# Kernel optimization log

Measured on AMD Instinct MI355X. Metric: run time of the kernel, lower is better.

Reference implementation:

```python
import math, functools
import jax, jax.numpy as jnp
from jax import lax
import numpy as np

D_MODEL = 4096
BATCH = 2
SEQ = 4096
DEPTH = 2
DEC_BATCH = 8
DEC_SEQ = 2048

N_META = 16
GRID_W = 64
MIX_WIDTH = D_MODEL
GROUP_WIDTH = MIX_WIDTH // 4
D_FF = 4 * D_MODEL
EPS = 1e-6
CHUNK = 128

SSD_HEAD_DIM = 64
SSD_HEADS = GROUP_WIDTH // SSD_HEAD_DIM
SSD_GROUPS = 2
SSD_HPG = SSD_HEADS // SSD_GROUPS
SSD_STATE = 128
SSD_CONV_W = 5
D_INNER = GROUP_WIDTH
SSD_CONV_DIM = D_INNER + 2 * SSD_GROUPS * SSD_STATE
SSD_COLS = D_INNER + SSD_CONV_DIM + 2 * SSD_HEADS

SWA_HEAD_DIM = 128
SWA_HEADS = GROUP_WIDTH // SWA_HEAD_DIM
SWA_KV_HEADS = 2
SWA_WINDOW = 128
SWA_BLOCK = 128
SWA_COLS = (SWA_HEADS + 2 * SWA_KV_HEADS) * SWA_HEAD_DIM

NA_HEAD_DIM = 64
NA_HEADS = GROUP_WIDTH // NA_HEAD_DIM
NA_KH = 8
NA_KW = 16
NA_COLS = 3 * NA_HEADS * NA_HEAD_DIM

RET_HEADS = 8
RET_V_DIM = GROUP_WIDTH // RET_HEADS
RET_K_DIM = RET_V_DIM // 2
RET_COLS = 2 * RET_HEADS * RET_K_DIM + 2 * GROUP_WIDTH

IN_COLS = SSD_COLS + SWA_COLS + NA_COLS + RET_COLS


def rms_norm(x, w):
    xf = x.astype(jnp.float32)
    y = xf * lax.rsqrt(jnp.mean(xf * xf, axis=-1, keepdims=True) + EPS)
    return (y * w.astype(jnp.float32)).astype(x.dtype)


def chunk_decay_scan(q, k, v, log_a, include_diag):
    b, p = q.shape[:2]
    nc = p // CHUNK
    qc = q.reshape(b, nc, CHUNK, *q.shape[2:])
    kc = k.reshape(b, nc, CHUNK, *k.shape[2:])
    vc = v.reshape(b, nc, CHUNK, *v.shape[2:])
    acum = jnp.cumsum(log_a.astype(jnp.float32).reshape(b, nc, CHUNK, *log_a.shape[2:]), axis=2)
    mask = np.tril(np.ones((CHUNK, CHUNK), dtype=bool), k=0 if include_diag else -1)
    seg = jnp.where(mask[None, None, :, :, None, None],
                    acum[:, :, :, None] - acum[:, :, None, :], -jnp.inf)
    scores = jnp.einsum('bclgn,bcsgn->bclsg', qc, kc)
    y_intra = jnp.einsum('bclsgh,bcsghp->bclghp', scores[..., None] * jnp.exp(seg), vc)
    to_end = jnp.exp(acum[:, :, -1:] - acum)
    states = jnp.einsum('bcsgn,bcsghp->bcghnp', kc, vc * to_end[..., None])
    chunk_decay = jnp.exp(acum[:, :, -1])

    def step(carry, inp):
        st, dec = inp
        return carry * dec[..., None, None] + st, carry

    _, prev = lax.scan(step, jnp.zeros_like(states[:, 0]),
                       (jnp.swapaxes(states, 0, 1), jnp.swapaxes(chunk_decay, 0, 1)))
    prev = jnp.swapaxes(prev, 0, 1)
    y_inter = jnp.einsum('bclgn,bcghnp->bclghp', qc, prev) * jnp.exp(acum)[..., None]
    return (y_intra + y_inter).reshape(v.shape).astype(v.dtype)


def bidir_decay_scan(q, k, v_f, v_b, la_f, la_b):
    pad = CHUNK - N_META

    def front(a):
        return jnp.pad(a, [(0, 0), (pad, 0)] + [(0, 0)] * (a.ndim - 2))

    def rev(a):
        return jnp.flip(a, axis=1)

    qp, kp = front(q), front(k)
    fwd = chunk_decay_scan(qp, kp, front(v_f), front(la_f), True)
    bwd = rev(chunk_decay_scan(rev(qp), rev(kp), rev(front(v_b)), rev(front(la_b)), False))
    return (fwd + bwd)[:, pad:]


def centred_depthwise_conv(x, w, b):
    half = (SSD_CONV_W - 1) // 2
    y = lax.conv_general_dilated(x, w[:, None, :].astype(x.dtype), window_strides=(1,),
                                 padding=[(half, half)], dimension_numbers=('NWC', 'WIO', 'NWC'),
                                 feature_group_count=x.shape[-1])
    return y + b.astype(x.dtype)


def ssd_mixer(p, conv_w, conv_b, dt_bias, a_log, d_skip, norm_w):
    bsz, L = p.shape[:2]
    z, xbc, dt = jnp.split(p, [D_INNER, D_INNER + SSD_CONV_DIM], axis=-1)
    xbc = jax.nn.silu(centred_depthwise_conv(xbc, conv_w, conv_b))
    xs, bm, cm = jnp.split(xbc, [D_INNER, D_INNER + SSD_GROUPS * SSD_STATE], axis=-1)
    xs = xs.reshape(bsz, L, SSD_GROUPS, SSD_HPG, SSD_HEAD_DIM)
    bm = bm.reshape(bsz, L, SSD_GROUPS, SSD_STATE)
    cm = cm.reshape(bsz, L, SSD_GROUPS, SSD_STATE)
    dt = jax.nn.softplus(dt.astype(jnp.float32) + dt_bias.reshape(-1).astype(jnp.float32))
    dt = dt.reshape(bsz, L, 2, SSD_GROUPS, SSD_HPG)
    la = dt * (-jnp.exp(a_log.astype(jnp.float32))).reshape(2, SSD_GROUPS, SSD_HPG)
    v = xs[:, :, None] * dt[..., None]
    y = bidir_decay_scan(cm, bm, v[:, :, 0], v[:, :, 1], la[:, :, 0], la[:, :, 1])
    y = y + xs * d_skip.reshape(SSD_GROUPS, SSD_HPG, 1)
    y = y.reshape(bsz, L, D_INNER).astype(jnp.float32) * jax.nn.silu(z.astype(jnp.float32))
    yg = y.reshape(bsz, L, SSD_GROUPS, D_INNER // SSD_GROUPS)
    yg = yg * lax.rsqrt(jnp.mean(yg * yg, axis=-1, keepdims=True) + EPS)
    return (yg.reshape(bsz, L, D_INNER) * norm_w.astype(jnp.float32)).astype(p.dtype)


def alibi_slopes(n):
    return (2.0 ** (-8.0 * np.arange(1, n + 1) / n)).astype(np.float32)


def swa_mixer(p, sink):
    bsz, L = p.shape[:2]
    t = L - N_META
    g, r, dh, blk = SWA_KV_HEADS, SWA_HEADS // SWA_KV_HEADS, SWA_HEAD_DIM, SWA_BLOCK
    nb = t // blk
    scale = dh ** -0.5
    q, k, v = jnp.split(p, [SWA_HEADS * dh, (SWA_HEADS + g) * dh], axis=-1)
    q = q.reshape(bsz, L, g, r, dh)
    k = k.reshape(bsz, L, g, dh)
    v = v.reshape(bsz, L, g, dh)
    qm, qr = q[:, :N_META], q[:, N_META:]
    km, kr = k[:, :N_META], k[:, N_META:]
    vm, vr = v[:, :N_META], v[:, N_META:]
    slopes = alibi_slopes(SWA_HEADS).reshape(g, r)
    sink = sink.astype(jnp.float32).reshape(g, r)

    qb = qr.reshape(bsz, nb, blk, g, r, dh)

    def band(a):
        ap = jnp.pad(a, ((0, 0), (blk, blk), (0, 0), (0, 0)))
        return jnp.concatenate([ap[:, j * blk: j * blk + t].reshape(bsz, nb, blk, g, dh) for j in range(3)], axis=2)

    kb, vb = band(kr), band(vr)
    rel = np.arange(3 * blk)[None, :] - blk - np.arange(blk)[:, None]
    dist = np.abs(rel).astype(np.float32)
    key_pos = np.arange(nb)[:, None] * blk - blk + np.arange(3 * blk)[None, :]
    valid = (np.abs(rel) <= SWA_WINDOW)[None] & ((key_pos >= 0) & (key_pos < t))[:, None, :]
    s_band = (jnp.einsum('bnqgrd,bnkgd->bngrqk', qb, kb).astype(jnp.float32) * scale
              - slopes[:, :, None, None] * dist)
    s_band = jnp.where(valid[None, :, None, None], s_band, -jnp.inf)
    s_meta = jnp.einsum('bnqgrd,bmgd->bngrqm', qb, km).astype(jnp.float32) * scale
    s_sink = jnp.broadcast_to(sink[None, None, :, :, None, None], s_meta.shape[:-1] + (1,))
    probs = jax.nn.softmax(jnp.concatenate([s_band, s_meta, s_sink], axis=-1), axis=-1)
    o_real = (jnp.einsum('bngrqk,bnkgd->bnqgrd', probs[..., :3 * blk], vb)
              + jnp.einsum('bngrqm,bmgd->bnqgrd', probs[..., 3 * blk:3 * blk + N_META], vm))
    o_real = o_real.reshape(bsz, t, SWA_HEADS * dh)

    k0, v0 = kr[:, :blk], vr[:, :blk]
    mdist = N_META + np.arange(blk)[None, :] - np.arange(N_META)[:, None]
    sm_real = (jnp.einsum('bqgrd,bkgd->bgrqk', qm, k0).astype(jnp.float32) * scale
               - slopes[:, :, None, None] * mdist.astype(np.float32))
    sm_real = jnp.where((mdist <= SWA_WINDOW)[None, None, None], sm_real, -jnp.inf)
    sm_meta = jnp.einsum('bqgrd,bmgd->bgrqm', qm, km).astype(jnp.float32) * scale
    sm_sink = jnp.broadcast_to(sink[None, :, :, None, None], sm_meta.shape[:-1] + (1,))
    pm = jax.nn.softmax(jnp.concatenate([sm_real, sm_meta, sm_sink], axis=-1), axis=-1)
    o_meta = (jnp.einsum('bgrqk,bkgd->bqgrd', pm[..., :blk], v0)
              + jnp.einsum('bgrqm,bmgd->bqgrd', pm[..., blk:blk + N_META], vm))
    o_meta = o_meta.reshape(bsz, N_META, SWA_HEADS * dh)
    return jnp.concatenate([o_meta, o_real], axis=1).astype(p.dtype)


def na_mixer(p, rpb):
    bsz, L = p.shape[:2]
    t = L - N_META
    h, dh = NA_HEADS, NA_HEAD_DIM
    rows = t // GRID_W
    kh = min(NA_KH, rows)
    scale = dh ** -0.5
    q, k, v = [a.reshape(bsz, L, h, dh) for a in jnp.split(p, 3, axis=-1)]
    qm, km, vm = q[:, :N_META], k[:, :N_META], v[:, :N_META]
    qg = q[:, N_META:].reshape(bsz, rows, GRID_W, h, dh)
    kg = k[:, N_META:].reshape(bsz, rows, GRID_W, h, dh)
    vg = v[:, N_META:].reshape(bsz, rows, GRID_W, h, dh)
    col_start = np.clip(np.arange(GRID_W) - NA_KW // 2, 0, GRID_W - NA_KW)
    col_idx = col_start[:, None] + np.arange(NA_KW)[None, :]
    col_off = col_idx - np.arange(GRID_W)[:, None] + NA_KW - 1
    rpb = rpb.astype(jnp.float32)

    def row_block(r):
        q_r = lax.dynamic_index_in_dim(qg, r, axis=1, keepdims=False)
        r0 = jnp.clip(r - kh // 2, 0, rows - kh)
        k_sel = lax.dynamic_slice_in_dim(kg, r0, kh, axis=1)[:, :, col_idx]
        v_sel = lax.dynamic_slice_in_dim(vg, r0, kh, axis=1)[:, :, col_idx]
        s = jnp.einsum('bchd,bkcwhd->bhckw', q_r, k_sel).astype(jnp.float32) * scale
        row_off = r0 + jnp.arange(kh) - r + NA_KH - 1
        bias = rpb[:, row_off[:, None, None], col_off[None, :, :]]
        s = s + jnp.transpose(bias, (0, 2, 1, 3))[None]
        s_m = jnp.einsum('bchd,bmhd->bhcm', q_r, km).astype(jnp.float32) * scale
        probs = jax.nn.softmax(jnp.concatenate([s.reshape(bsz, h, GRID_W, kh * NA_KW), s_m], axis=-1), axis=-1)
        pw = probs[..., :kh * NA_KW].reshape(bsz, h, GRID_W, kh, NA_KW)
        o = (jnp.einsum('bhckw,bkcwhd->bchd', pw, v_sel)
             + jnp.einsum('bhcm,bmhd->bchd', probs[..., kh * NA_KW:], vm))
        return o.astype(p.dtype)

    o_real = lax.map(row_block, jnp.arange(rows))
    o_real = jnp.moveaxis(o_real, 0, 1).reshape(bsz, t, h * dh)

    kw0 = kg[:, :kh, :NA_KW].reshape(bsz, kh * NA_KW, h, dh)
    vw0 = vg[:, :kh, :NA_KW].reshape(bsz, kh * NA_KW, h, dh)
    s_w = jnp.einsum('bqhd,bkhd->bhqk', qm, kw0).astype(jnp.float32) * scale
    s_mm = jnp.einsum('bqhd,bmhd->bhqm', qm, km).astype(jnp.float32) * scale
    pm = jax.nn.softmax(jnp.concatenate([s_w, s_mm], axis=-1), axis=-1)
    o_meta = (jnp.einsum('bhqk,bkhd->bqhd', pm[..., :kh * NA_KW], vw0)
              + jnp.einsum('bhqm,bmhd->bqhd', pm[..., kh * NA_KW:], vm))
    o_meta = o_meta.reshape(bsz, N_META, h * dh)
    return jnp.concatenate([o_meta, o_real], axis=1).astype(p.dtype)

# ... rest of the reference not shown
```

## Files before the change

### kernel.hip

```cpp
#include <hip/hip_runtime.h>
#include <cstdio>
#include <cstdint>

#ifndef N_LAUNCH_MODE
#define N_LAUNCH_MODE 1
#endif

constexpr int D = 4096, FF = 16384;
constexpr int NREAL = 24576, NSEQ = 10, NMETA = 16, MP = 24832;
constexpr int META0 = NREAL;
constexpr int NTOK = NREAL + NSEQ * NMETA;
constexpr int IN_N = 10496, P_LD = 10240;
constexpr int IN_SRC = 10272;
constexpr int PC_Z = 0, PC_XBC = 1024, PC_SWA = 2560, PC_NA = 4096, PC_RET = 7168;
constexpr float EPS = 1e-6f;

constexpr size_t MiB = 1u << 20;
constexpr size_t WS_CTL = 0, CTL_ZERO_BYTES = 65536;
constexpr size_t SZ_WIN = (size_t)IN_N * D * 2, SZ_WOUT = (size_t)D * D * 2, SZ_WUP = (size_t)FF * D * 2, SZ_WDN = (size_t)D * FF * 2;
constexpr size_t WS_WIN = 8 * MiB;
constexpr size_t WS_WOUT = WS_WIN + 2 * SZ_WIN;
constexpr size_t WS_WUP = WS_WOUT + 2 * SZ_WOUT;
constexpr size_t WS_WDN = WS_WUP + 2 * SZ_WUP;
constexpr size_t WS_HM = WS_WDN + 2 * SZ_WDN;
// ... 603 lines not shown

constexpr int XPITCH = 144;
constexpr int SA_BIMG = 0, SA_XP = 73728, SA_DEC = 110592;
constexpr int SC_CIMG = 0, SC_BIMG = 36864, SC_XP = 73728, SC_DEC = 110592, SC_XCH = 126976;
static_assert(SC_XCH + 4096 <= RING_BYTES, "scan LDS map");

constexpr int NHS = 24;

__device__ __forceinline__ float wave_incl_scan(float v, int lane) {
#pragma unroll
    for (int o = 1; o < 64; o <<= 1) { const float u = __shfl_up(v, o); if (lane >= o) v += u; }
    return v;
}
constexpr float LOG2E_G = 1.4426950408889634f;
__device__ __forceinline__ void decay_setup(LAS float* dec, float laf0, float laf1, float lab0, float lab1, float dtf0, float dtf1, float dtb0, float dtb1, int lane, float& cfe, float& cbe) {
    laf0 *= LOG2E_G; laf1 *= LOG2E_G; lab0 *= LOG2E_G; lab1 *= LOG2E_G;
    float f0 = wave_incl_scan(laf0, lane), f1 = wave_incl_scan(laf1, lane);
    const float ft = __shfl(f0, 63); f1 += ft;
    float b0 = wave_incl_scan(lab0, lane), b1 = wave_incl_scan(lab1, lane);
    const float bt = __shfl(b0, 63); b1 += bt;
    cfe = __shfl(f1, 63); cbe = __shfl(b1, 63);
    dec[lane] = f0; dec[64 + lane] = f1;
    dec[128 + lane] = b0 - lab0; dec[192 + lane] = b1 - lab1;
    dec[256 + lane] = __log2f(dtf0) - f0; dec[320 + lane] = __log2f(dtf1) - f1;
    dec[384 + lane] = (b0 - lab0) + __log2f(dtb0); dec[448 + lane] = (b1 - lab1) + __log2f(dtb1);
    LDS_WAIT();
}
struct DecRaw { float laf0, laf1, lab0, lab1, dtf0, dtf1, dtb0, dtb1; };
template <bool SSD>
__device__ __forceinline__ DecRaw decay_raw(const Frame& F, KArgs& a, int layer, int s, int c, int h, int lane) {
    const int r0 = chunk_row(s, c, lane), r1 = chunk_row(s, c, 64 + lane);
    DecRaw d{0.f, 0.f, 0.f, 0.f, 0.f, 0.f, 0.f, 0.f};
    if (SSD) {
        const float* DTL = (const float*)(F.ws + WS_DTL);
        if (r0 >= 0) { const float* p = DTL + (size_t)r0 * 64; d.dtf0 = p[h]; d.dtb0 = p[16 + h]; d.laf0 = p[32 + h]; d.lab0 = p[48 + h]; }
        if (r1 >= 0) { const float* p = DTL + (size_t)r1 * 64; d.dtf1 = p[h]; d.dtb1 = p[16 + h]; d.laf1 = p[32 + h]; d.lab1 = p[48 + h]; }
    } else {
        const float x0 = a.in[13][layer * 16 + h], x1 = a.in[13][layer * 16 + 8 + h];
        const float lgf = fminf(x0, 0.f) - log1pf(__expf(-fabsf(x0))), lgb = fminf(x1, 0.f) - log1pf(__expf(-fabsf(x1)));
        if (r0 >= 0) { d.laf0 = lgf; d.lab0 = lgb; d.dtf0 = 0.125f; d.dtb0 = 0.125f; }
        if (r1 >= 0) { d.laf1 = lgf; d.lab1 = lgb; d.dtf1 = 0.125f; d.dtb1 = 0.125f; }
    }
    return d;
}
template <bool SSD>
__device__ __forceinline__ void decay_load(const Frame& F, KArgs& a, int layer, int s, int c, int h, int lane, LAS float* dec, float& cfe, float& cbe) {
    const DecRaw d = decay_raw<SSD>(F, a, layer, s, c, h, lane);
    decay_setup(dec, d.laf0, d.laf1, d.lab0, d.lab1, d.dtf0, d.dtf1, d.dtb0, d.dtb1, lane, cfe, cbe);
}
template <int NROWS, int PPR>
__device__ __forceinline__ void stage_rows_ld(v4u (&v)[NROWS * PPR / NTHREADS], const bf16* src, int ld, int col0, int s, int c, int t0, int tid) {
    static_assert((NROWS * PPR) % NTHREADS == 0, "stage_rows");
#pragma unroll
    for (int q = 0; q < NROWS * PPR / NTHREADS; ++q) { const int idx = tid + q * NTHREADS, r = idx / PPR, pc = idx % PPR;
        if (c != 0) v[q] = *(const v4u*)(src + (size_t)(seq_start(s) + (c - 1) * 128 + t0 + r) * ld + col0 + pc * 8);
        else { const int row = chunk_row(s, c, t0 + r); v[q] = row >= 0 ? *(const v4u*)(src + (size_t)row * ld + col0 + pc * 8) : (v4u){0u, 0u, 0u, 0u}; } }
}
template <int NROWS, int PPR>
__device__ __forceinline__ void stage_rows_st(const v4u (&v)[NROWS * PPR / NTHREADS], LAS unsigned char* dst, int pitchB, int tid) {
#pragma unroll
    for (int q = 0; q < NROWS * PPR / NTHREADS; ++q) { const int idx = tid + q * NTHREADS, r = idx / PPR, pc = idx % PPR; *(LAS v4u*)(dst + r * pitchB + pc * 16) = v[q]; }
}
template <int NROWS, int PPR>
__device__ __forceinline__ void stage_rows(LAS unsigned char* dst, int pitchB, const bf16* src, int ld, int col0, int s, int c, int t0, int tid) {
    v4u v[NROWS * PPR / NTHREADS]; stage_rows_ld<NROWS, PPR>(v, src, ld, col0, s, c, t0, tid); stage_rows_st<NROWS, PPR>(v, dst, pitchB, tid);
}
template <bool FAST = false>
__device__ __forceinline__ void xblock_load(v4u (&xr)[4], const bf16* src, int ld, int col0, int s, int c, int sb, int lane) {
    if (FAST && c != 0) {
        const bf16* base = src + (size_t)(seq_start(s) + (c - 1) * 128 + sb * 32) * ld + col0;
#pragma unroll
        for (int q = 0; q < 4; ++q) { const unsigned off = (unsigned)(((lane >> 3) + 8 * q) * ld + (lane & 7) * 8) * 2u; xr[q] = *(const v4u*)((const unsigned char*)base + off); }
        return;
    }
#pragma unroll
    for (int q = 0; q < 4; ++q) { const int idx = lane + 64 * q, r = idx >> 3, pc = idx & 7; const int row = chunk_row(s, c, sb * 32 + r);
        xr[q] = row >= 0 ? *(const v4u*)(src + (size_t)row * ld + col0 + pc * 8) : (v4u){0u, 0u, 0u, 0u}; }
}
__device__ __forceinline__ void xblock_store(const v4u (&xr)[4], LAS unsigned char* xp, int lane) {
#pragma unroll
    for (int q = 0; q < 4; ++q) { const int idx = lane + 64 * q, r = idx >> 3, pc = idx & 7; *(LAS v4u*)(xp + r * XPITCH + pc * 16) = xr[q]; }
}

template <int NK>
__device__ __forceinline__ void scanA_job(const LAS unsigned char* bimg, LAS unsigned char* xp, const LAS float* dec, float cfe,
                                          const bf16* xsrc, int xld, int xcol0, int s, int c, bf16* locf, bf16* locb, int lane, const v4u (&xr0)[4]) {
    constexpr int NKP2 = (NK + 8) * 2, NPASS = NK / 64;
    const int g = lane >> 4, i = lane & 15;
#pragma unroll 1
    for (int np = 0; np < NPASS; ++np) {
        f32x4 Lf[4][4], Lb[4][4];
#pragma unroll
        for (int pt = 0; pt < 4; ++pt)
#pragma unroll
            for (int nt = 0; nt < 4; ++nt) { Lf[pt][nt] = (f32x4){0.f, 0.f, 0.f, 0.f}; Lb[pt][nt] = (f32x4){0.f, 0.f, 0.f, 0.f}; }
        v4u xr[4];
        if (np == 0) {
#pragma unroll
            for (int q = 0; q < 4; ++q) xr[q] = xr0[q]; } else xblock_load(xr, xsrc, xld, xcol0, s, c, 0, lane);
#pragma unroll 1
        for (int sb = 0; sb < 4; ++sb) {
            xblock_store(xr, xp, lane);
            if (sb < 3) xblock_load(xr, xsrc, xld, xcol0, s, c, sb + 1, lane);
            float wf[8], wb[8];
            { const LAS float* d = dec + sb * 32 + 8 * g;
              const f32x4 a0 = *(const LAS f32x4*)(d + 256), a1 = *(const LAS f32x4*)(d + 260), b0 = *(const LAS f32x4*)(d + 384), b1 = *(const LAS f32x4*)(d + 388);
#pragma unroll
              for (int j = 0; j < 4; ++j) { wf[j] = __builtin_amdgcn_exp2f(cfe + a0[j]); wf[4 + j] = __builtin_amdgcn_exp2f(cfe + a1[j]); wb[j] = __builtin_amdgcn_exp2f(b0[j]); wb[4 + j] = __builtin_amdgcn_exp2f(b1[j]); } }
            LDS_WAIT();
            bf16x8 xaf[4], xab[4];
#pragma unroll
            for (int pt = 0; pt < 4; ++pt) {
                const LAS unsigned char* ap = xp + (8 * g + (i >> 2)) * XPITCH + (16 * pt + 4 * (i & 3)) * 2;
                const bf16x8 raw = cat4(lds_tr(ap), lds_tr(ap + 4 * XPITCH));
                float x[8]; unpack8(__builtin_bit_cast(v4u, raw), x);
                float xf[8], xb[8];
#pragma unroll
                for (int j = 0; j < 8; ++j) { xf[j] = x[j] * wf[j]; xb[j] = x[j] * wb[j]; }
                xaf[pt] = pack8(xf); xab[pt] = pack8(xb);
            }
#pragma unroll
            for (int nt = 0; nt < 4; ++nt) {
                const LAS unsigned char* bp = bimg + (sb * 32 + 8 * g + (i >> 2)) * NKP2 + (np * 64 + 16 * nt + 4 * (i & 3)) * 2;
                const bf16x8 bb = cat4(lds_tr(bp), lds_tr(bp + 4 * NKP2));
#pragma unroll
                for (int pt = 0; pt < 4; ++pt) { Lf[pt][nt] = mfma16(xaf[pt], bb, Lf[pt][nt]); Lb[pt][nt] = mfma16(xab[pt], bb, Lb[pt][nt]); }
            }
// ... 50 lines not shown
            __syncthreads();
            bf16* lf = LOC + ((size_t)(cid * NHS + 16 + h) * 2) * 8192 + vh * 64 * 64;
            int lz = F.lane; asm volatile("" : "+v"(lz));
            scanA_job<64>(F.lds + SA_BIMG + hd * 18432, xp, dec, cfe, P, P_LD, PC_RET + 1024 + h * 128 + vh * 64, s, c, lf, lf + 8192, lz, xr0);
            if (F.lane == 0 && vh == 0) { CDEC[(cid * NHS + 16 + h) * 2] = __builtin_amdgcn_exp2f(cfe); CDEC[(cid * NHS + 16 + h) * 2 + 1] = __builtin_amdgcn_exp2f(cbe); }
        }
        }
    DYN_LOOP_END(q)
    __syncthreads();
}

__device__ __forceinline__ void p_scanB(const Frame& F, KArgs& a) {
    const bf16* LOC = (const bf16*)(F.ws + WS_LOC);
    const float* CDEC = (const float*)(F.ws + WS_CDEC);
    bf16* SIN = (bf16*)(F.ws + WS_SIN);
    for (int it = blockIdx.x; it < 960; it += F.G) {
        const int sl = it & 1, dir = (it >> 1) & 1, hs = (it >> 2) % NHS, s = (it >> 2) / NHS;
        const int nch = s < 2 ? 33 : 17, cb = s < 2 ? s * 33 : 66 + (s - 2) * 17;
        const int e = sl * 4096 + F.tid * 8;
        v4u lv[33]; float dv[33];
#pragma unroll
        for (int k = 0; k < 33; ++k) { const int kk = k < nch ? k : nch - 1; const int c = dir == 0 ? kk : nch - 1 - kk; const size_t o = ((size_t)((cb + c) * NHS + hs) * 2 + dir) * 8192 + e;
            lv[k] = *(const v4u*)(LOC + o); dv[k] = CDEC[((cb + c) * NHS + hs) * 2 + dir]; }
        float run[8];
#pragma unroll
        for (int j = 0; j < 8; ++j) run[j] = 0.f;
#pragma unroll
        for (int k = 0; k < 33; ++k) {
            if (k < nch) { const int c = dir == 0 ? k : nch - 1 - k; const size_t o = ((size_t)((cb + c) * NHS + hs) * 2 + dir) * 8192 + e;
                v4u w; w.x = pk2(run[0], run[1]); w.y = pk2(run[2], run[3]); w.z = pk2(run[4], run[5]); w.w = pk2(run[6], run[7]);
                *(v4u*)(SIN + o) = w;
                float l[8]; unpack8(lv[k], l);
#pragma unroll
                for (int j = 0; j < 8; ++j) run[j] = run[j] * dv[k] + l[j]; }
        }
    }
}

template <int NK>
__device__ __forceinline__ void scanC_job(f32x4 (&y)[4][4], const LAS unsigned char* cimg, const LAS unsigned char* bimg, LAS unsigned char* xp, const LAS float* dec, float cbe,
                                          const bf16* xsrc, int xld, int xcol0, int s, int c, int lbase, float dskip, const bf16* sinf, const bf16* sinb, int lane, const v4u (&xr0)[4]) {
    constexpr int NKP2 = (NK + 8) * 2, KS = NK / 32;
    const int g = lane >> 4, i = lane & 15;
#pragma unroll
    for (int lt = 0; lt < 4; ++lt)
#pragma unroll
        for (int pt = 0; pt < 4; ++pt) y[lt][pt] = (f32x4){0.f, 0.f, 0.f, 0.f};
    v4u xr[4];
#pragma unroll
    for (int q = 0; q < 4; ++q) xr[q] = xr0[q];
#pragma unroll 1
    for (int sb = 0; sb < 4; ++sb) {
        xblock_store(xr, xp, lane);
        if (sb < 3) xblock_load<true>(xr, xsrc, xld, xcol0, s, c, sb + 1, lane);
        const LAS float* d = dec + sb * 32 + 4 * g;
        const f32x4 A0 = *(const LAS f32x4*)(d + 256), A1 = *(const LAS f32x4*)(d + 272), B0 = *(const LAS f32x4*)(d + 384), B1 = *(const LAS f32x4*)(d + 400);
        LDS_WAIT();
        bf16x8 xf[4];
#pragma unroll
        for (int pt = 0; pt < 4; ++pt) { const LAS unsigned char* ap = xp + (4 * g + (i >> 2)) * XPITCH + (16 * pt + 4 * (i & 3)) * 2; xf[pt] = cat4(lds_tr(ap), lds_tr(ap + 16 * XPITCH)); }
#pragma unroll
        for (int lt = 0; lt < 4; ++lt) {
            const int l = lbase + 16 * lt + i;
            const float cfl = dec[l], ebl = dec[128 + l];
            f32x4 t0 = (f32x4){0.f, 0.f, 0.f, 0.f}, t1 = (f32x4){0.f, 0.f, 0.f, 0.f};
#pragma unroll
            for (int kk = 0; kk < KS; ++kk) { const bf16x8 cf = *(const LAS bf16x8*)(cimg + (16 * lt + i) * NKP2 + (kk * 32 + 8 * g) * 2);
                const bf16x8 b0 = *(const LAS bf16x8*)(bimg + (sb * 32 + i) * NKP2 + (kk * 32 + 8 * g) * 2), b1 = *(const LAS bf16x8*)(bimg + (sb * 32 + 16 + i) * NKP2 + (kk * 32 + 8 * g) * 2);
                t0 = mfma16(b0, cf, t0); t1 = mfma16(b1, cf, t1); }
            float m[8];
            const int lt_lo = lbase + 16 * lt;
            if (sb * 32 + 31 < lt_lo) {
#pragma unroll
                for (int r = 0; r < 4; ++r) { m[r] = t0[r] * __builtin_amdgcn_exp2f(cfl + A0[r]); m[4 + r] = t1[r] * __builtin_amdgcn_exp2f(cfl + A1[r]); }
            } else if (sb * 32 > lt_lo + 15) {
#pragma unroll
                for (int r = 0; r < 4; ++r) { m[r] = t0[r] * __builtin_amdgcn_exp2f(B0[r] - ebl); m[4 + r] = t1[r] * __builtin_amdgcn_exp2f(B1[r] - ebl); }
            } else {
#pragma unroll
                for (int r = 0; r < 4; ++r) {
                    const int s0 = sb * 32 + 4 * g + r, s1 = s0 + 16;
                    m[r] = t0[r] * __builtin_amdgcn_exp2f(s0 <= l ? cfl + A0[r] : B0[r] - ebl) + (s0 == l ? dskip : 0.f);
                    m[4 + r] = t1[r] * __builtin_amdgcn_exp2f(s1 <= l ? cfl + A1[r] : B1[r] - ebl) + (s1 == l ? dskip : 0.f);
                }
            }
            const bf16x8 af = pack8(m);
#pragma unroll
            for (int pt = 0; pt < 4; ++pt) y[lt][pt] = mfma16(xf[pt], af, y[lt][pt]);
            __builtin_amdgcn_sched_barrier(0);
        }
    }
#pragma unroll 1
    for (int dir = 0; dir < 2; ++dir) {
        const bf16* S = dir == 0 ? sinf : sinb;
        bf16x8 sf[4][KS];
#pragma unroll
        for (int pt = 0; pt < 4; ++pt)
#pragma unroll
            for (int kk = 0; kk < KS; ++kk) sf[pt][kk] = *(const bf16x8*)(S + (size_t)(16 * pt + i) * NK + kk * 32 + 8 * g);
        float sc[4];
#pragma unroll
        for (int lt = 0; lt < 4; ++lt) { const int l = lbase + 16 * lt + i; sc[lt] = dir == 0 ? __builtin_amdgcn_exp2f(dec[l]) : __builtin_amdgcn_exp2f(cbe - dec[128 + l]); }
#pragma unroll
        for (int lt = 0; lt < 4; ++lt) {
            bf16x8 cf[KS];
#pragma unroll
            for (int kk = 0; kk < KS; ++kk) cf[kk] = *(const LAS bf16x8*)(cimg + (16 * lt + i) * NKP2 + (kk * 32 + 8 * g) * 2);
#pragma unroll
            for (int pt = 0; pt < 4; ++pt) {
                f32x4 t = (f32x4){0.f, 0.f, 0.f, 0.f};
#pragma unroll
                for (int kk = 0; kk < KS; ++kk) t = mfma16(sf[pt][kk], cf[kk], t);
                y[lt][pt] = y[lt][pt] + t * sc[lt];
            }
        }
    }
}

__device__ __forceinline__ void p_scanC(const Frame& F, KArgs& a, int layer) {
    const bf16* P = (const bf16*)(F.ws + WS_P);
    const bf16* XBC = (const bf16*)(F.ws + WS_XBC);
    const bf16* SIN = (const bf16*)(F.ws + WS_SIN);
    bf16* XN = (bf16*)(F.ws + WS_XN);
    LAS unsigned char* xp = F.lds + SC_XP + F.wave * 4608;
    LAS float* dec = (LAS float*)(F.lds + SC_DEC + F.wave * 2048);
    LAS float* xch = (LAS float*)(F.lds + SC_XCH);
    const int NBG = bg_entries(2, layer);
    DYN_LOOP_BEGIN(q, 1616 + NBG, layer * 4 + 2)
        int u; const int be = bg_split(q, 1616, NBG, u);
        if (be >= 0) { bg_entry(F, a, 2, layer, be); } else {
        const bool ssd = u < 808; const int uu = ssd ? u : u - 808; const int cid = uu >> 2, sub = uu & 3;
        int s, c; chunk_decode(cid, s, c);
        __syncthreads();
        float cfe, cbe; f32x4 y[4][4];
        int tz = F.tid; asm volatile("" : "+v"(tz));
        if (ssd) {
            const int grp = sub >> 1, lh = sub & 1, h = grp * 8 + F.wave;
            v4u sc_[2], sb_[4]; stage_rows_ld<64, 16>(sc_, XBC, 1536, 1280 + grp * 128, s, c, lh * 64, tz); stage_rows_ld<128, 16>(sb_, XBC, 1536, 1024 + grp * 128, s, c, 0, tz);
            const DecRaw dr = decay_raw<true>(F, a, layer, s, c, h, tz & 63);
            v4u xr0[4]; xblock_load<true>(xr0, XBC, 1536, h * 64, s, c, 0, tz & 63);
            stage_rows_st<64, 16>(sc_, F.lds + SC_CIMG, 272, tz); stage_rows_st<128, 16>(sb_, F.lds + SC_BIMG, 272, tz);
            decay_setup(dec, dr.laf0, dr.laf1, dr.lab0, dr.lab1, dr.dtf0, dr.dtf1, dr.dtb0, dr.dtb1, tz & 63, cfe, cbe);
            __syncthreads();
            const bf16* sf = SIN + ((size_t)(cid * NHS + h) * 2) * 8192;
            int ly = F.lane; asm volatile("" : "+v"(ly));
            scanC_job<128>(y, F.lds + SC_CIMG, F.lds + SC_BIMG, xp, dec, cbe, XBC, 1536, h * 64, s, c, lh * 64, a.in[9][layer * 16 + h], sf, sf + 8192, ly, xr0);
            int lz = F.lane; asm volatile("" : "+v"(lz)); const int g = lz >> 4, i = lz & 15;
            v2u zz[4][4]; int rowl[4];
#pragma unroll
            for (int lt = 0; lt < 4; ++lt) { rowl[lt] = chunk_row(s, c, lh * 64 + 16 * lt + i);
#pragma unroll
                for (int pt = 0; pt < 4; ++pt) zz[lt][pt] = rowl[lt] >= 0 ? *(const v2u*)(P + (size_t)rowl[lt] * P_LD + PC_Z + h * 64 + 16 * pt + 4 * g) : (v2u){0u, 0u}; }
#pragma unroll
            for (int lt = 0; lt < 4; ++lt) { float acc = 0.f;
#pragma unroll
                for (int pt = 0; pt < 4; ++pt) { const f32x4 zf = (f32x4){bflo(zz[lt][pt].x), bfhi(zz[lt][pt].x), bflo(zz[lt][pt].y), bfhi(zz[lt][pt].y)};
#pragma unroll
                    for (int r = 0; r < 4; ++r) { const float v = y[lt][pt][r] * siluf(zf[r]); y[lt][pt][r] = v; acc += v * v; } }
                acc += __shfl_xor(acc, 16); acc += __shfl_xor(acc, 32);
                if (g == 0) xch[F.wave * 64 + 16 * lt + i] = acc; }
            __syncthreads();
            const float* nw = a.in[10] + layer * 1024 + h * 64;
#pragma unroll
            for (int lt = 0; lt < 4; ++lt) { float tot = 0.f;
#pragma unroll
                for (int w = 0; w < 8; ++w) tot += xch[w * 64 + 16 * lt + i];
                const float rstd = rsqrtf(tot * (1.f / 512.f) + EPS);
                if (rowl[lt] >= 0) {
#pragma unroll
                    for (int pt = 0; pt < 4; ++pt) { const f32x4 wv = *(const f32x4*)(nw + 16 * pt + 4 * g); const f32x4 o = y[lt][pt] * rstd * wv;
                        *(v2u*)(XN + (size_t)rowl[lt] * D + h * 64 + 16 * pt + 4 * g) = (v2u){pk2(o[0], o[1]), pk2(o[2], o[3])}; } } }
        } else {
            const int hd = F.wave >> 2, vh = (F.wave >> 1) & 1, lh = F.wave & 1, h = sub * 2 + hd;
            v4u sq_[2][2], sk_[2][2];
#pragma unroll
            for (int k = 0; k < 2; ++k) { stage_rows_ld<128, 8>(sq_[k], P, P_LD, PC_RET + (sub * 2 + k) * 64, s, c, 0, tz); stage_rows_ld<128, 8>(sk_[k], P, P_LD, PC_RET + 512 + (sub * 2 + k) * 64, s, c, 0, tz); }
            const DecRaw dr = decay_raw<false>(F, a, layer, s, c, h, tz & 63);
            v4u xr0[4]; xblock_load<true>(xr0, P, P_LD, PC_RET + 1024 + h * 128 + vh * 64, s, c, 0, tz & 63);
#pragma unroll
            for (int k = 0; k < 2; ++k) { stage_rows_st<128, 8>(sq_[k], F.lds + SC_CIMG + k * 18432, 144, tz); stage_rows_st<128, 8>(sk_[k], F.lds + SC_BIMG + k * 18432, 144, tz); }
            decay_setup(dec, dr.laf0, dr.laf1, dr.lab0, dr.lab1, dr.dtf0, dr.dtf1, dr.dtb0, dr.dtb1, tz & 63, cfe, cbe);
            __syncthreads();
            const bf16* sf = SIN + ((size_t)(cid * NHS + 16 + h) * 2) * 8192 + vh * 64 * 64;
            int ly = F.lane; asm volatile("" : "+v"(ly));
            scanC_job<64>(y, F.lds + SC_CIMG + hd * 18432 + lh * 64 * 144, F.lds + SC_BIMG + hd * 18432, xp, dec, cbe, P, P_LD, PC_RET + 1024 + h * 128 + vh * 64, s, c, lh * 64, 0.f, sf, sf + 8192, ly, xr0);
            int lz = F.lane; asm volatile("" : "+v"(lz)); const int g = lz >> 4, i = lz & 15;
            v2u gz[4][4]; int rowl[4]; float sm[4], sq[4];
#pragma unroll
            for (int lt = 0; lt < 4; ++lt) { rowl[lt] = chunk_row(s, c, lh * 64 + 16 * lt + i);
#pragma unroll
                for (int pt = 0; pt < 4; ++pt) gz[lt][pt] = rowl[lt] >= 0 ? *(const v2u*)(P + (size_t)rowl[lt] * P_LD + PC_RET + 2048 + h * 128 + vh * 64 + 16 * pt + 4 * g) : (v2u){0u, 0u}; }
#pragma unroll
            for (int lt = 0; lt < 4; ++lt) { float a1 = 0.f, a2 = 0.f;
#pragma unroll
                for (int pt = 0; pt < 4; ++pt)
#pragma unroll
                    for (int r = 0; r < 4; ++r) { const float v = y[lt][pt][r]; a1 += v; a2 += v * v; }
                a1 += __shfl_xor(a1, 16); a1 += __shfl_xor(a1, 32); a2 += __shfl_xor(a2, 16); a2 += __shfl_xor(a2, 32); sm[lt] = a1; sq[lt] = a2;
                if (g == 0) { xch[(F.wave * 64 + 16 * lt + i) * 2] = a1; xch[(F.wave * 64 + 16 * lt + i) * 2 + 1] = a2; } }
            __syncthreads();
            const int pw = F.wave ^ 2;
#pragma unroll
            for (int lt = 0; lt < 4; ++lt) {
                const float t1 = sm[lt] + xch[(pw * 64 + 16 * lt + i) * 2], t2 = sq[lt] + xch[(pw * 64 + 16 * lt + i) * 2 + 1];
                const float mu = t1 * (1.f / 128.f), var = fmaxf(t2 * (1.f / 128.f) - mu * mu, 0.f), rstd = rsqrtf(var + 1e-5f);
                if (rowl[lt] >= 0) {
#pragma unroll
                    for (int pt = 0; pt < 4; ++pt) { const f32x4 gf = (f32x4){bflo(gz[lt][pt].x), bfhi(gz[lt][pt].x), bflo(gz[lt][pt].y), bfhi(gz[lt][pt].y)}; f32x4 o;
#pragma unroll
                        for (int r = 0; r < 4; ++r) o[r] = (y[lt][pt][r] - mu) * rstd * siluf(gf[r]);
                        *(v2u*)(XN + (size_t)rowl[lt] * D + 3072 + h * 128 + vh * 64 + 16 * pt + 4 * g) = (v2u){pk2(o[0], o[1]), pk2(o[2], o[3])}; } } }
        }
        }
    DYN_LOOP_END(q)
    __syncthreads();
}

constexpr int SW_KB = 0, SW_VB = 34816, SW_BLK = 17408;
__device__ __forceinline__ void swa_blk_load(v4u (&kv)[4], const bf16* P, int s, int kb, int nkb, int grp, int tid) {
#pragma unroll
    for (int q = 0; q < 4; ++q) { const int idx = tid + q * NTHREADS, isv = idx >> 10, r = (idx >> 4) & 63, pc = idx & 15;
        int row; if (kb >= 0) row = seq_start(s) + kb * 64 + r; else row = r < NMETA ? META0 + s * NMETA + r : -1;
        kv[q] = row >= 0 ? *(const v4u*)(P + (size_t)row * P_LD + PC_SWA + 1024 + isv * 256 + grp * 128 + pc * 8) : (v4u){0u, 0u, 0u, 0u}; }
}
__device__ __forceinline__ void swa_blk_store(const v4u (&kv)[4], LAS unsigned char* lds, int buf, int tid) {
#pragma unroll
    for (int q = 0; q < 4; ++q) { const int idx = tid + q * NTHREADS, isv = idx >> 10, r = (idx >> 4) & 63, pc = idx & 15;
        *(LAS v4u*)(lds + (isv ? SW_VB : SW_KB) + buf * SW_BLK + r * 272 + pc * 16) = kv[q]; }
}
__device__ __forceinline__ void swa_unit(const Frame& F, KArgs& a, int layer, int u) {
    const bf16* P = (const bf16*)(F.ws + WS_P);
// ... 82 lines not shown
                for (int dt = 0; dt < 8; ++dt) { const f32x4 o = O[qt][dt] * inv; *(v2u*)(XN + (size_t)row * D + 1024 + hq * 128 + 16 * dt + 4 * g2) = (v2u){pk2(o[0], o[1]), pk2(o[2], o[3])}; } }
        }
    }
}
constexpr int NA_STG = 36864, NA_V = 18432, NA_RPB = 73728;
__device__ __forceinline__ void na_row_load(v4u (&kv)[4], const bf16* P, int s, int kr, int hp, int tid) {
#pragma unroll
    for (int q = 0; q < 4; ++q) { const int idx = tid + q * NTHREADS, isv = idx >> 10, hd = (idx >> 9) & 1, tok = (idx >> 3) & 63, pc = idx & 7;
        int row; if (kr >= 0) row = seq_start(s) + kr * 64 + tok; else row = tok < NMETA ? META0 + s * NMETA + tok : -1;
        kv[q] = row >= 0 ? *(const v4u*)(P + (size_t)row * P_LD + PC_NA + 1024 * (1 + isv) + (hp * 2 + hd) * 64 + pc * 8) : (v4u){0u, 0u, 0u, 0u}; }
}
__device__ __forceinline__ void na_row_store(const v4u (&kv)[4], LAS unsigned char* lds, int buf, int tid) {
#pragma unroll
    for (int q = 0; q < 4; ++q) { const int idx = tid + q * NTHREADS, isv = idx >> 10, hd = (idx >> 9) & 1, tok = (idx >> 3) & 63, pc = idx & 7;
        *(LAS v4u*)(lds + buf * NA_STG + isv * NA_V + hd * 9216 + tok * 144 + pc * 16) = kv[q]; }
}
__device__ __forceinline__ void na_unit(const Frame& F, KArgs& a, int layer, int u) {
    const bf16* P = (const bf16*)(F.ws + WS_P);
    bf16* XN = (bf16*)(F.ws + WS_XN);
    constexpr float LOG2E = 1.4426950408889634f;
    LAS float* rpbl = (LAS float*)(F.lds + NA_RPB);
    {
        int s, R, hp;
        if (u < 768) { hp = u & 7; const int q4 = u >> 3; if (q4 < 32) { s = q4 >> 4; R = (q4 & 15) * 4; } else { s = 2 + ((q4 - 32) >> 3); R = ((q4 - 32) & 7) * 4; } }
        else { hp = (u - 768) & 7; s = (u - 768) >> 3; R = -1; }
        const int T = seq_T(s), st0 = seq_start(s), nrows = T >> 6;
        int tz = F.tid; asm volatile("" : "+v"(tz));
        const int lane = tz & 63, g = lane >> 4, i = lane & 15;
        const int hd = F.wave >> 2, ct = F.wave & 3, h = hp * 2 + hd;
        int kr_lo, kr_hi;
        if (R >= 0) { int a0 = R - 4; a0 = a0 < 0 ? 0 : (a0 > nrows - 8 ? nrows - 8 : a0); int a1 = R + 3 - 4; a1 = a1 < 0 ? 0 : (a1 > nrows - 8 ? nrows - 8 : a1); kr_lo = a0; kr_hi = a1 + 7; }
        else { kr_lo = 0; kr_hi = 7; }
        const int nst = kr_hi - kr_lo + 2;
        const int c0 = 16 * ct, c = c0 + i;
        int cw = c0 - 8; cw = cw < 0 ? 0 : (cw > 32 ? 32 : cw);
        int cs = c - 8; cs = cs < 0 ? 0 : (cs > 48 ? 48 : cs);
        if (R < 0) { cw = 0; cs = 0; }
        const int nqr = R < 0 ? 1 : 4;
        int boff[8];
#pragma unroll
        for (int r = 0; r < 4; ++r) { const int k0 = cw + 4 * g + r, k1 = k0 + 16; const bool v0 = (k0 >= cs && k0 <= cs + 15), v1 = (k1 >= cs && k1 <= cs + 15);
            boff[r] = v0 ? (R >= 0 ? k0 - c + 15 : 0) : 31; boff[4 + r] = v1 ? (R >= 0 ? k1 - c + 15 : 0) : 31; }
        bf16x8 qf[4][2];
#pragma unroll
        for (int qr = 0; qr < 4; ++qr) { int row;
            if (R >= 0) row = st0 + (R + qr) * 64 + c; else row = META0 + s * NMETA + i;
#pragma unroll
            for (int kk = 0; kk < 2; ++kk) qf[qr][kk] = *(const bf16x8*)(P + (size_t)row * P_LD + PC_NA + h * 64 + kk * 32 + 8 * g); }
        f32x4 O[4][4]; float lp[4] = {0.f, 0.f, 0.f, 0.f};
#pragma unroll
        for (int qr = 0; qr < 4; ++qr)
#pragma unroll
            for (int dt = 0; dt < 4; ++dt) O[qr][dt] = (f32x4){0.f, 0.f, 0.f, 0.f};
        v4u kv[4];
        na_row_load(kv, P, s, kr_lo, hp, tz);
        __syncthreads();
        for (int e = tz; e < 2 * 512; e += NTHREADS) { const int hd2 = e >> 9, ro = (e >> 5) & 15, col = e & 31;
            rpbl[e] = col == 31 ? -1e30f : (ro < 15 ? a.in[12][((size_t)layer * 16 + hp * 2 + hd2) * 465 + ro * 31 + col] * LOG2E : 0.f); }
#pragma unroll 1
        for (int b = 0; b < nst; ++b) {
            const int buf = b & 1;
            na_row_store(kv, F.lds, buf, tz);
            if (b + 1 < nst) na_row_load(kv, P, s, (b + 1 < nst - 1) ? kr_lo + b + 1 : -1, hp, tz);
            __syncthreads();
            const bool ismeta = (b == nst - 1);
            const int kr = kr_lo + b;
            const LAS unsigned char* kb_ = F.lds + buf * NA_STG + hd * 9216;
            const LAS unsigned char* vb_ = kb_ + NA_V;
            const int kc0 = ismeta ? 0 : cw;
            bf16x8 kf0[2], kf1[2];
#pragma unroll
            for (int kk = 0; kk < 2; ++kk) { kf0[kk] = *(const LAS bf16x8*)(kb_ + (kc0 + i) * 144 + (kk * 32 + 8 * g) * 2); kf1[kk] = *(const LAS bf16x8*)(kb_ + (kc0 + 16 + i) * 144 + (kk * 32 + 8 * g) * 2); }
            bf16x8 vf[4];
#pragma unroll
            for (int dt = 0; dt < 4; ++dt) { const LAS unsigned char* ap = vb_ + (kc0 + 4 * g + (i >> 2)) * 144 + (16 * dt + 4 * (i & 3)) * 2; vf[dt] = cat4(lds_tr(ap), lds_tr(ap + 16 * 144)); }
#pragma unroll
            for (int qr = 0; qr < 4; ++qr) {
                if (qr >= nqr) continue;
                int r0 = 0, roff = 15;
                if (R >= 0) { r0 = R + qr - 4; r0 = r0 < 0 ? 0 : (r0 > nrows - 8 ? nrows - 8 : r0); roff = kr - (R + qr) + 7; }
                if (!ismeta && (kr < r0 || kr > r0 + 7)) continue;
                f32x4 t0 = (f32x4){0.f, 0.f, 0.f, 0.f}, t1 = (f32x4){0.f, 0.f, 0.f, 0.f};
#pragma unroll
                for (int kk = 0; kk < 2; ++kk) { t0 = mfma16(kf0[kk], qf[qr][kk], t0); t1 = mfma16(kf1[kk], qf[qr][kk], t1); }
                float m[8]; float ls = 0.f;
                if (ismeta) {
#pragma unroll
                    for (int r = 0; r < 4; ++r) { const float p0 = (4 * g + r < NMETA) ? __builtin_amdgcn_exp2f(fminf(t0[r] * (0.125f * LOG2E), 86.f)) : 0.f; m[r] = p0; m[4 + r] = 0.f; ls += p0; }
                } else {
                    const LAS float* bp = rpbl + hd * 512 + roff * 32;
#pragma unroll
                    for (int r = 0; r < 4; ++r) {
                        const float b0 = bp[boff[r]], b1 = bp[boff[4 + r]];
                        const float a0 = t0[r] * (0.125f * LOG2E) + b0, a1 = t1[r] * (0.125f * LOG2E) + b1;
                        const float p0 = __builtin_amdgcn_exp2f(fminf(a0, 86.f)), p1 = __builtin_amdgcn_exp2f(fminf(a1, 86.f));
                        m[r] = p0; m[4 + r] = p1; ls += p0 + p1;
                    }
                }
                lp[qr] += ls;
                const bf16x8 af = pack8(m);
#pragma unroll
                for (int dt = 0; dt < 4; ++dt) O[qr][dt] = mfma16(vf[dt], af, O[qr][dt]);
            }
            __builtin_amdgcn_sched_barrier(0);
        }
        int lz = F.lane; asm volatile("" : "+v"(lz)); const int g2 = lz >> 4, i2 = lz & 15;
#pragma unroll
        for (int qr = 0; qr < 4; ++qr) {
            if (qr >= nqr) continue;
            float l = lp[qr]; l += __shfl_xor(l, 16); l += __shfl_xor(l, 32);
            const float inv = __builtin_amdgcn_rcpf(l);
            int row; bool ok = true;
            if (R >= 0) row = st0 + (R + qr) * 64 + c0 + i2; else { row = META0 + s * NMETA + i2; ok = (ct == 0); }
            if (ok) {
#pragma unroll
                for (int dt = 0; dt < 4; ++dt) { const f32x4 o = O[qr][dt] * inv; *(v2u*)(XN + (size_t)row * D + 2048 + h * 64 + 16 * dt + 4 * g2) = (v2u){pk2(o[0], o[1]), pk2(o[2], o[3])}; } }
        }
    }
}
__device__ __forceinline__ void p_attn(const Frame& F, KArgs& a, int layer) {
    const int NBG = bg_entries(0, layer);
    DYN_LOOP_BEGIN(q, 1636 + NBG, layer * 4 + 0)
        int u; const int be = bg_split(q, 1636, NBG, u);
        if (be >= 0) { bg_entry(F, a, 0, layer, be); } else {
        int su = -1, nu = -1;
        if (u < 768) su = u; else if (u < 1536) nu = u - 768; else if (u < 1556) su = 768 + (u - 1536); else nu = 768 + (u - 1556);
        if (su >= 0) swa_unit(F, a, layer, su); else na_unit(F, a, layer, nu);
        }
    DYN_LOOP_END(q)
    __syncthreads();
}

constexpr int N_PHASES = 22;
__global__ void __launch_bounds__(NTHREADS, 2) fwd_kernel(Args args_v) {
    extern __shared__ __attribute__((aligned(16))) unsigned char lds[];
#define MKFRAME() Frame F; F.lds = (LAS unsigned char*)lds; F.tid = opaque_tid(wave_s); F.lane = F.tid & 63; F.wave = __builtin_amdgcn_readfirstlane(F.tid >> 6); \
    F.G = gridDim.x; F.gw = blockIdx.x * NWAVES + F.wave; F.NGW = F.G * NWAVES; KArgs* kap = (KArgs*)__builtin_amdgcn_kernarg_segment_ptr(); asm volatile("" : "+s"(kap)); KArgs& args = *kap; F.ws = args.ws; F.out = args.out
    LAS unsigned char* const ldsp = (LAS unsigned char*)lds;
#define GEMM_PTRS() KArgs* kap = (KArgs*)__builtin_amdgcn_kernarg_segment_ptr(); asm volatile("" : "+s"(kap)); unsigned char* ws = kap->ws; float* outp = kap->out; (void)outp
    const int wave_s = __builtin_amdgcn_readfirstlane((int)threadIdx.x >> 6);
    volatile LAS unsigned* MISC = (volatile LAS unsigned*)(ldsp + MISC_OFF);
    for (int u = threadIdx.x; u < (LDS_BYTES - LDSCTL_OFF) / 4; u += NTHREADS) ((LAS unsigned*)(ldsp + LDSCTL_OFF))[u] = 0u;
    __syncthreads();
    unsigned* ctl = (unsigned*)(args_v.ws + WS_CTL);
    const bool multi = (args_v.ph_hi - args_v.ph_lo) > 1;
    if (multi) {
        XcdBarrier bar = xcd_barrier_post(ctl + CW_BAR, MISC + 8);
        if (threadIdx.x == 0) { unsigned nloc, nx; xcd_barrier_complete(ctl + CW_BAR, bar.x, nloc, nx); MISC[8] = nloc; MISC[9] = nx; }
        __syncthreads();
    }
#ifndef PHMASK
#define PHMASK 0xFFF
#endif
#define PHM(k) ((PHMASK >> ((k) == 0 ? 0 : ((k) == 21 ? 11 : (((k) - 1) % 10) + 1))) & 1)
#define KAP_() ((KArgs*)__builtin_amdgcn_kernarg_segment_ptr())
#define IN(k) (PHM(k) && KAP_()->ph_lo <= (k) && (k) < KAP_()->ph_hi)
#define BAR_() do { XcdBarrier b_; b_.bar = (unsigned*)(KAP_()->ws + WS_CTL) + CW_BAR; b_.x = xb_xcc_id(); b_.st = (volatile LAS unsigned*)((LAS unsigned char*)lds + MISC_OFF) + 8; xcd_barrier(b_, wave_s == 0 && opaque_lane() == 0); } while (0)
// ... 84 lines not shown
```

Baseline: 16.09 ms.

## Prefetch two neighbourhood-attention key rows ahead and drop fast-path row addressing

The neighbourhood-attention loop now keeps two register buffers of K/V rows and issues the global load two rows ahead, unrolling the row loop by two so each buffer maps to a fixed LDS slot. This is meant to hide more global-load latency behind the MFMA work. The same change removes the FAST specialisation of xblock_load and the c!=0 shortcut in stage_rows_ld, so every load now goes through chunk_row. That adds per-row index arithmetic in the SSD and retention scans and raises register pressure in the attention loop.

Result: no change. 16.03 ms (-0.4%).

```diff
diff --git a/kernel.hip b/kernel.hip
--- a/kernel.hip
+++ b/kernel.hip
@@ -679,9 +679,8 @@
 __device__ __forceinline__ void stage_rows_ld(v4u (&v)[NROWS * PPR / NTHREADS], const bf16* src, int ld, int col0, int s, int c, int t0, int tid) {
     static_assert((NROWS * PPR) % NTHREADS == 0, "stage_rows");
 #pragma unroll
-    for (int q = 0; q < NROWS * PPR / NTHREADS; ++q) { const int idx = tid + q * NTHREADS, r = idx / PPR, pc = idx % PPR;
-        if (c != 0) v[q] = *(const v4u*)(src + (size_t)(seq_start(s) + (c - 1) * 128 + t0 + r) * ld + col0 + pc * 8);
-        else { const int row = chunk_row(s, c, t0 + r); v[q] = row >= 0 ? *(const v4u*)(src + (size_t)row * ld + col0 + pc * 8) : (v4u){0u, 0u, 0u, 0u}; } }
+    for (int q = 0; q < NROWS * PPR / NTHREADS; ++q) { const int idx = tid + q * NTHREADS, r = idx / PPR, pc = idx % PPR; const int row = chunk_row(s, c, t0 + r);
+        v[q] = row >= 0 ? *(const v4u*)(src + (size_t)row * ld + col0 + pc * 8) : (v4u){0u, 0u, 0u, 0u}; }
 }
 template <int NROWS, int PPR>
 __device__ __forceinline__ void stage_rows_st(const v4u (&v)[NROWS * PPR / NTHREADS], LAS unsigned char* dst, int pitchB, int tid) {
@@ -692,14 +691,7 @@
 __device__ __forceinline__ void stage_rows(LAS unsigned char* dst, int pitchB, const bf16* src, int ld, int col0, int s, int c, int t0, int tid) {
     v4u v[NROWS * PPR / NTHREADS]; stage_rows_ld<NROWS, PPR>(v, src, ld, col0, s, c, t0, tid); stage_rows_st<NROWS, PPR>(v, dst, pitchB, tid);
 }
-template <bool FAST = false>
 __device__ __forceinline__ void xblock_load(v4u (&xr)[4], const bf16* src, int ld, int col0, int s, int c, int sb, int lane) {
-    if (FAST && c != 0) {
-        const bf16* base = src + (size_t)(seq_start(s) + (c - 1) * 128 + sb * 32) * ld + col0;
-#pragma unroll
-        for (int q = 0; q < 4; ++q) { const unsigned off = (unsigned)(((lane >> 3) + 8 * q) * ld + (lane & 7) * 8) * 2u; xr[q] = *(const v4u*)((const unsigned char*)base + off); }
-        return;
-    }
 #pragma unroll
     for (int q = 0; q < 4; ++q) { const int idx = lane + 64 * q, r = idx >> 3, pc = idx & 7; const int row = chunk_row(s, c, sb * 32 + r);
         xr[q] = row >= 0 ? *(const v4u*)(src + (size_t)row * ld + col0 + pc * 8) : (v4u){0u, 0u, 0u, 0u}; }
@@ -856,7 +848,7 @@
 #pragma unroll 1
     for (int sb = 0; sb < 4; ++sb) {
         xblock_store(xr, xp, lane);
-        if (sb < 3) xblock_load<true>(xr, xsrc, xld, xcol0, s, c, sb + 1, lane);
+        if (sb < 3) xblock_load(xr, xsrc, xld, xcol0, s, c, sb + 1, lane);
         const LAS float* d = dec + sb * 32 + 4 * g;
         const f32x4 A0 = *(const LAS f32x4*)(d + 256), A1 = *(const LAS f32x4*)(d + 272), B0 = *(const LAS f32x4*)(d + 384), B1 = *(const LAS f32x4*)(d + 400);
         LDS_WAIT();
@@ -942,7 +934,7 @@
             const int grp = sub >> 1, lh = sub & 1, h = grp * 8 + F.wave;
             v4u sc_[2], sb_[4]; stage_rows_ld<64, 16>(sc_, XBC, 1536, 1280 + grp * 128, s, c, lh * 64, tz); stage_rows_ld<128, 16>(sb_, XBC, 1536, 1024 + grp * 128, s, c, 0, tz);
             const DecRaw dr = decay_raw<true>(F, a, layer, s, c, h, tz & 63);
-            v4u xr0[4]; xblock_load<true>(xr0, XBC, 1536, h * 64, s, c, 0, tz & 63);
+            v4u xr0[4]; xblock_load(xr0, XBC, 1536, h * 64, s, c, 0, tz & 63);
             stage_rows_st<64, 16>(sc_, F.lds + SC_CIMG, 272, tz); stage_rows_st<128, 16>(sb_, F.lds + SC_BIMG, 272, tz);
             decay_setup(dec, dr.laf0, dr.laf1, dr.lab0, dr.lab1, dr.dtf0, dr.dtf1, dr.dtb0, dr.dtb1, tz & 63, cfe, cbe);
             __syncthreads();
@@ -980,7 +972,7 @@
 #pragma unroll
             for (int k = 0; k < 2; ++k) { stage_rows_ld<128, 8>(sq_[k], P, P_LD, PC_RET + (sub * 2 + k) * 64, s, c, 0, tz); stage_rows_ld<128, 8>(sk_[k], P, P_LD, PC_RET + 512 + (sub * 2 + k) * 64, s, c, 0, tz); }
             const DecRaw dr = decay_raw<false>(F, a, layer, s, c, h, tz & 63);
-            v4u xr0[4]; xblock_load<true>(xr0, P, P_LD, PC_RET + 1024 + h * 128 + vh * 64, s, c, 0, tz & 63);
+            v4u xr0[4]; xblock_load(xr0, P, P_LD, PC_RET + 1024 + h * 128 + vh * 64, s, c, 0, tz & 63);
 #pragma unroll
             for (int k = 0; k < 2; ++k) { stage_rows_st<128, 8>(sq_[k], F.lds + SC_CIMG + k * 18432, 144, tz); stage_rows_st<128, 8>(sk_[k], F.lds + SC_BIMG + k * 18432, 144, tz); }
             decay_setup(dec, dr.laf0, dr.laf1, dr.lab0, dr.lab1, dr.dtf0, dr.dtf1, dr.dtb0, dr.dtb1, tz & 63, cfe, cbe);
@@ -1169,16 +1161,20 @@
         for (int qr = 0; qr < 4; ++qr)
 #pragma unroll
             for (int dt = 0; dt < 4; ++dt) O[qr][dt] = (f32x4){0.f, 0.f, 0.f, 0.f};
-        v4u kv[4];
-        na_row_load(kv, P, s, kr_lo, hp, tz);
+        v4u kv[2][4];
+        na_row_load(kv[0], P, s, kr_lo, hp, tz);
+        na_row_load(kv[1], P, s, (1 < nst - 1) ? kr_lo + 1 : -1, hp, tz);
         __syncthreads();
         for (int e = tz; e < 2 * 512; e += NTHREADS) { const int hd2 = e >> 9, ro = (e >> 5) & 15, col = e & 31;
             rpbl[e] = col == 31 ? -1e30f : (ro < 15 ? a.in[12][((size_t)layer * 16 + hp * 2 + hd2) * 465 + ro * 31 + col] * LOG2E : 0.f); }
 #pragma unroll 1
-        for (int b = 0; b < nst; ++b) {
-            const int buf = b & 1;
-            na_row_store(kv, F.lds, buf, tz);
-            if (b + 1 < nst) na_row_load(kv, P, s, (b + 1 < nst - 1) ? kr_lo + b + 1 : -1, hp, tz);
+        for (int b2 = 0; b2 < nst; b2 += 2) {
+#pragma unroll
+          for (int e = 0; e < 2; ++e) {
+            const int b = b2 + e; if (b >= nst) break;
+            const int buf = e;
+            na_row_store(kv[e], F.lds, buf, tz);
+            if (b + 2 < nst) na_row_load(kv[e], P, s, (b + 2 < nst - 1) ? kr_lo + b + 2 : -1, hp, tz);
             __syncthreads();
             const bool ismeta = (b == nst - 1);
             const int kr = kr_lo + b;
@@ -1220,6 +1216,7 @@
                 for (int dt = 0; dt < 4; ++dt) O[qr][dt] = mfma16(vf[dt], af, O[qr][dt]);
             }
             __builtin_amdgcn_sched_barrier(0);
+          }
         }
         int lz = F.lane; asm volatile("" : "+v"(lz)); const int g2 = lz >> 4, i2 = lz & 15;
 #pragma unroll
```
